# Performance work log

Hardware: AMD Instinct MI355X
Metric: run time of the kernel (lower is better)

The kernel has to match this reference:

```python
"""Hybrid diffusion / flow-matching backbone block over latent tokens with a context prefix.

Inputs:
  x      (BATCH, SEQ, D_MODEL)      noisy latent tokens, flattened grid of width GRID_W
  c      (BATCH, D_MODEL)           per-sample conditioning (timestep + pooled condition)
  ctx    (BATCH, CTX_LEN, D_MODEL)  context tokens (no grid, no position)
  c_ctx  (D_MODEL,)                 learned constant conditioning vector for context tokens
  per-layer weights stacked along a leading DEPTH axis, plus a final RMSNorm gain.
Output:
  latent stream (BATCH, SEQ, D_MODEL) after DEPTH layers and a final RMSNorm.

Each layer (shared by context and latent tokens):
  adaLN-modulated RMSNorm -> single combined q/k/v projection whose columns are split
  into two parallel head groups:
    A) differential attention (two softmax maps, difference weights values, learned
       lambda, per-head RMSNorm, 2-D axial rotary on latent q/k)
    B) 2-D neighbourhood attention over a clamped min(8,ROWS) x 16 grid window with a
       learned per-head 2-D relative position bias
  latent queries read their latent keys plus ALL context keys in one softmax; context
  queries read context keys only -> concatenation over head groups -> output projection
  -> gated residual; adaLN-modulated RMSNorm -> squared-ReLU MLP -> gated residual.
"""
import math
import jax, jax.numpy as jnp
from jax import lax

D_MODEL = 1024
BATCH = 32
SEQ = 2048
DEPTH = 1

GRID_W = 64
CTX_LEN = 256
HEAD_DIM = 64
MIX_WIDTH = D_MODEL
DIFF_WIDTH = MIX_WIDTH // 2
NA_WIDTH = MIX_WIDTH - DIFF_WIDTH
DIFF_HEADS = DIFF_WIDTH // (2 * HEAD_DIM)
NA_HEADS = NA_WIDTH // HEAD_DIM
NA_KH_MAX = 8
NA_KW = 16
D_FF = 4 * D_MODEL
ROPE_BASE = 10000.0
ROPE_FREQS = HEAD_DIM // 4
Q_BLOCK = 128
EPS = 1e-6
NEG_INF = -1e30


def rmsnorm(x, g):
    xf = x.astype(jnp.float32)
    y = xf * lax.rsqrt(jnp.mean(xf * xf, axis=-1, keepdims=True) + EPS)
    return (y * g.astype(jnp.float32)).astype(x.dtype)


def modulate(h, shift, scale):
    return h * (1.0 + scale) + shift


def adaln_chunks(cond, w_mod_l, b_mod_l):
    mod = jax.nn.silu(cond) @ w_mod_l + b_mod_l
    return jnp.split(mod, 6, axis=-1)


def squared_relu_mlp(h, w1, w2):
    return jnp.square(jax.nn.relu(h @ w1)) @ w2


def axial_rope_tables(rows, cols):
    inv = ROPE_BASE ** (-jnp.arange(ROPE_FREQS, dtype=jnp.float32) / ROPE_FREQS)
    ang = jnp.stack([rows, cols], axis=-1).astype(jnp.float32)[..., None] * inv
    return jnp.cos(ang), jnp.sin(ang)


def apply_axial_rope(x, cos, sin):
    shape = x.shape
    xr = x.reshape(shape[:-1] + (2, 2, ROPE_FREQS))
    bshape = (shape[1],) + (1,) * (x.ndim - 3) + (2, ROPE_FREQS)
    c = cos.reshape(bshape).astype(x.dtype)
    s = sin.reshape(bshape).astype(x.dtype)
    x1 = xr[..., 0, :]
    x2 = xr[..., 1, :]
    out = jnp.stack([x1 * c - x2 * s, x1 * s + x2 * c], axis=-2)
    return out.reshape(shape)


def unpack_q(q):
    B, L = q.shape[:2]
    q_d = q[..., :DIFF_WIDTH].reshape(B, L, DIFF_HEADS, 2, HEAD_DIM)
    q_n = q[..., DIFF_WIDTH:].reshape(B, L, NA_HEADS, HEAD_DIM)
    return q_d, q_n


def unpack_kv(kv):
    B, L = kv.shape[:2]
    k_d = kv[..., :DIFF_WIDTH].reshape(B, L, DIFF_HEADS, 2, HEAD_DIM)
    k_n = kv[..., DIFF_WIDTH:MIX_WIDTH].reshape(B, L, NA_HEADS, HEAD_DIM)
    v_d = kv[..., MIX_WIDTH:MIX_WIDTH + DIFF_WIDTH].reshape(B, L, DIFF_HEADS, 2 * HEAD_DIM)
    v_n = kv[..., MIX_WIDTH + DIFF_WIDTH:].reshape(B, L, NA_HEADS, HEAD_DIM)
    return k_d, k_n, v_d, v_n


def diff_lambda(lq1, lk1, lq2, lk2, lam_init):
    f = jnp.float32
    return (jnp.exp(jnp.sum(lq1.astype(f) * lk1.astype(f)))
            - jnp.exp(jnp.sum(lq2.astype(f) * lk2.astype(f))) + lam_init)


def diff_attend(qi, k, v, lam):
    s = jnp.einsum('bqhid,bkhid->bhiqk', qi, k).astype(jnp.float32) * HEAD_DIM ** -0.5
    p = jax.nn.softmax(s, axis=-1)
    a = p[:, :, 0] - lam * p[:, :, 1]
    return jnp.einsum('bhqk,bkhd->bqhd', a.astype(v.dtype), v)


def diff_head_norm(o, g, lam_init):
    return rmsnorm(o, g) * (1.0 - lam_init)


def diff_attention_latent(q, k, v, k_ctx, v_ctx, lam):
    B, S = q.shape[:2]
    keys = jnp.concatenate([k, k_ctx], axis=1)
    vals = jnp.concatenate([v, v_ctx], axis=1)
    nb = S // Q_BLOCK
    qb = jnp.moveaxis(q.reshape((B, nb, Q_BLOCK) + q.shape[2:]), 1, 0)
    o = lax.map(lambda qi: diff_attend(qi, keys, vals, lam), qb)
    return jnp.moveaxis(o, 0, 1).reshape(B, S, DIFF_HEADS, 2 * HEAD_DIM)


def softmax_attention(q, k, v):
    s = jnp.einsum('bqhd,bkhd->bhqk', q, k).astype(jnp.float32) * HEAD_DIM ** -0.5
    p = jax.nn.softmax(s, axis=-1)
    return jnp.einsum('bhqk,bkhd->bqhd', p.astype(v.dtype), v)


def neighbourhood_attention_latent(q, k, v, k_ctx, v_ctx, rpb):
    B, S, H, dh = q.shape
    rows = S // GRID_W
    kh = min(NA_KH_MAX, rows)
    qg = q.reshape(B, rows, GRID_W, H, dh)
    kg = k.reshape(B, rows, GRID_W, H, dh)
    vg = v.reshape(B, rows, GRID_W, H, dh)
    jq = jnp.arange(GRID_W)
    col_start = jnp.clip(jq - NA_KW // 2, 0, GRID_W - NA_KW)
    in_win = (jq[None, :] >= col_start[:, None]) & (jq[None, :] < col_start[:, None] + NA_KW)
    dc_idx = jnp.clip(jq[None, :] - jq[:, None] + NA_KW - 1, 0, 2 * NA_KW - 2)
    kr = jnp.arange(kh)
    scale = HEAD_DIM ** -0.5

    def row_block(r):
        start = jnp.clip(r - kh // 2, 0, rows - kh)
        q_r = lax.dynamic_index_in_dim(qg, r, axis=1, keepdims=False)
        k_s = lax.dynamic_slice_in_dim(kg, start, kh, axis=1)
        v_s = lax.dynamic_slice_in_dim(vg, start, kh, axis=1)
        s_lat = jnp.einsum('bqhd,bxkhd->bhqxk', q_r, k_s).astype(jnp.float32) * scale
        dr_idx = start + kr - r + NA_KH_MAX - 1
        bias = jnp.transpose(rpb[:, dr_idx][:, :, dc_idx], (0, 2, 1, 3))
        s_lat = jnp.where(in_win[:, None, :], s_lat + bias.astype(jnp.float32), NEG_INF)
        s_lat = s_lat.reshape(B, H, GRID_W, kh * GRID_W)
        s_ctx = jnp.einsum('bqhd,bchd->bhqc', q_r, k_ctx).astype(jnp.float32) * scale
        p = jax.nn.softmax(jnp.concatenate([s_lat, s_ctx], axis=-1), axis=-1).astype(v.dtype)
        n_lat = kh * GRID_W
        o = (jnp.einsum('bhqn,bnhd->bqhd', p[..., :n_lat], v_s.reshape(B, n_lat, H, dh))
             + jnp.einsum('bhqc,bchd->bqhd', p[..., n_lat:], v_ctx))
        return o

    o = lax.map(row_block, jnp.arange(rows))
    return jnp.moveaxis(o, 0, 1).reshape(B, S, H, dh)


def setup_inputs(seed: int = 0) -> dict:
    key = jax.random.key(seed)
    ks = jax.random.split(key, 19)

    def nrm(k, shape, s):
        return s * jax.random.normal(k, shape, jnp.float32)

    return {
        'x': nrm(ks[0], (BATCH, SEQ, D_MODEL), 1.0),
        'c': nrm(ks[1], (BATCH, D_MODEL), 1.0),
        'ctx': nrm(ks[2], (BATCH, CTX_LEN, D_MODEL), 1.0),
        'c_ctx': nrm(ks[3], (D_MODEL,), 1.0),
        'w_mod': nrm(ks[4], (DEPTH, D_MODEL, 6 * D_MODEL), 0.5 * D_MODEL ** -0.5),
        'b_mod': nrm(ks[5], (DEPTH, 6 * D_MODEL), 0.02),
        'norm1_g': 1.0 + nrm(ks[6], (DEPTH, D_MODEL), 0.02),
        'w_in': nrm(ks[7], (DEPTH, D_MODEL, 3 * MIX_WIDTH), D_MODEL ** -0.5),
        'lam_q1': nrm(ks[8], (DEPTH, HEAD_DIM), 0.1),
        'lam_k1': nrm(ks[9], (DEPTH, HEAD_DIM), 0.1),
        'lam_q2': nrm(ks[10], (DEPTH, HEAD_DIM), 0.1),
        'lam_k2': nrm(ks[11], (DEPTH, HEAD_DIM), 0.1),
        'diff_subln_g': 1.0 + nrm(ks[12], (DEPTH, 2 * HEAD_DIM), 0.02),
        'na_rpb': nrm(ks[13], (DEPTH, NA_HEADS, 2 * NA_KH_MAX - 1, 2 * NA_KW - 1), 0.1),
        'w_out': nrm(ks[14], (DEPTH, MIX_WIDTH, D_MODEL), MIX_WIDTH ** -0.5),
        'norm2_g': 1.0 + nrm(ks[15], (DEPTH, D_MODEL), 0.02),
        'w_fc1': nrm(ks[16], (DEPTH, D_MODEL, D_FF), D_MODEL ** -0.5),
        'w_fc2': nrm(ks[17], (DEPTH, D_FF, D_MODEL), D_FF ** -0.5),
        'final_g': 1.0 + nrm(ks[18], (D_MODEL,), 0.02),
    }


def reference(x, c, ctx, c_ctx, w_mod, b_mod, norm1_g, w_in, lam_q1, lam_k1, lam_q2, lam_k2,
              diff_subln_g, na_rpb, w_out, norm2_g, w_fc1, w_fc2, final_g):
    B, S, _ = x.shape
    pos = jnp.arange(S)
    cos, sin = axial_rope_tables(pos // GRID_W, pos % GRID_W)
    for l in range(DEPTH):
        lam_init = 0.8 - 0.6 * math.exp(-0.3 * l)
        lam = diff_lambda(lam_q1[l], lam_k1[l], lam_q2[l], lam_k2[l], lam_init)
        sh_a, sc_a, g_a, sh_m, sc_m, g_m = [m[:, None, :] for m in adaln_chunks(c, w_mod[l], b_mod[l])]
        csh_a, csc_a, cg_a, csh_m, csc_m, cg_m = adaln_chunks(c_ctx, w_mod[l], b_mod[l])

        h = modulate(rmsnorm(x, norm1_g[l]), sh_a, sc_a)
        hc = modulate(rmsnorm(ctx, norm1_g[l]), csh_a, csc_a)
        proj = h @ w_in[l]
        q_d, q_n = unpack_q(proj[..., :MIX_WIDTH])
        k_d, k_n, v_d, v_n = unpack_kv(proj[..., MIX_WIDTH:])
        kc_d, kc_n, vc_d, vc_n = unpack_kv(hc @ w_in[l, :, MIX_WIDTH:])
        q_d = apply_axial_rope(q_d, cos, sin)
        k_d = apply_axial_rope(k_d, cos, sin)
        o_d = diff_head_norm(diff_attention_latent(q_d, k_d, v_d, kc_d, vc_d, lam),
                             diff_subln_g[l], lam_init)
        o_n = neighbourhood_attention_latent(q_n, k_n, v_n, kc_n, vc_n, na_rpb[l])
        mixed = jnp.concatenate([o_d.reshape(B, S, DIFF_WIDTH), o_n.reshape(B, S, NA_WIDTH)], axis=-1)

        if l < DEPTH - 1:
            qc_d, qc_n = unpack_q(hc @ w_in[l, :, :MIX_WIDTH])
            oc_d = diff_head_norm(diff_attend(qc_d, kc_d, vc_d, lam), diff_subln_g[l], lam_init)
            oc_n = softmax_attention(qc_n, kc_n, vc_n)
            mixed_c = jnp.concatenate([oc_d.reshape(B, CTX_LEN, DIFF_WIDTH),
                                       oc_n.reshape(B, CTX_LEN, NA_WIDTH)], axis=-1)
            ctx = ctx + cg_a * (mixed_c @ w_out[l])
            hc2 = modulate(rmsnorm(ctx, norm2_g[l]), csh_m, csc_m)
            ctx = ctx + cg_m * squared_relu_mlp(hc2, w_fc1[l], w_fc2[l])

        x = x + g_a * (mixed @ w_out[l])
        h2 = modulate(rmsnorm(x, norm2_g[l]), sh_m, sc_m)
        x = x + g_m * squared_relu_mlp(h2, w_fc1[l], w_fc2[l])
    return rmsnorm(x, final_g)
```

## Files before the change

### kernel.hip

```cpp
#include <hip/hip_runtime.h>
#include <cstdio>
#include <cstdint>

typedef unsigned short bf16_t;
typedef float f32x4 __attribute__((ext_vector_type(4)));
typedef float f32x2 __attribute__((ext_vector_type(2)));
typedef unsigned u32x4 __attribute__((ext_vector_type(4)));
typedef unsigned u32x2 __attribute__((ext_vector_type(2)));
typedef __bf16 bf16x2_t __attribute__((ext_vector_type(2)));

constexpr int NB = 32, SEQ = 2048, DM = 1024, CTX = 256, FF = 4096, NQKV = 3072, NKVC = 2048;
constexpr int MLAT = NB * SEQ, MCTX = NB * CTX, MALL = MLAT + MCTX;
constexpr int MODN = 6 * DM;
constexpr float EPS = 1e-6f;
constexpr float LOG2E = 1.4426950408889634f;
constexpr float C2 = 0.125f * LOG2E;
constexpr float LAM_INIT = 0.2f;
constexpr float NEGBIG = -1e30f;

constexpr size_t MiB = 1u << 20;
constexpr size_t WS_CTL = 0;
constexpr size_t WS_MOD = 1 * MiB;
constexpr size_t WS_BIAS1 = 2 * MiB;
constexpr size_t WS_ROPE = 3 * MiB;
// ... 120 lines not shown
        else { xr = p.ctx + (size_t)(row - MLAT) * DM; mrow = mod + (size_t)32 * MODN; }
        f32x4 v[4]; float ss = 0.f;
#pragma unroll
        for (int j = 0; j < 4; ++j) { v[j] = *((const f32x4*)xr + lane + 64 * j); ss += (v[j].x * v[j].x + v[j].y * v[j].y) + (v[j].z * v[j].z + v[j].w * v[j].w); }
        const float rstd = rsqrtf(wave_sum(ss) * (1.0f / DM) + EPS);
#pragma unroll
        for (int j = 0; j < 4; ++j) {
            const int col = 4 * lane + 256 * j;
            const f32x4 g = *(const f32x4*)(p.norm1_g + col), sh = *(const f32x4*)(mrow + col), sc = *(const f32x4*)(mrow + DM + col);
            const f32x4 h = (v[j] * rstd) * g * (sc + 1.0f) + sh;
            u32x2 o; o.x = pk2(h.x, h.y); o.y = pk2(h.z, h.w);
            *(u32x2*)(A1 + (size_t)row * DM + col) = o;
        }
    }
}
__global__ __launch_bounds__(512) void k_prep_a(Params p) {
    __shared__ __attribute__((aligned(16))) float scr[8][2112];
    const int wid = threadIdx.x >> 6, lane = threadIdx.x & 63;
    phase_prep_a(p, scr[wid], blockIdx.x * 8 + wid, gridDim.x * 8, lane);
}
__global__ __launch_bounds__(512) void k_prep_b(Params p) {
    __shared__ __attribute__((aligned(16))) float scr[8][2112];
    const int wid = threadIdx.x >> 6, lane = threadIdx.x & 63;
    phase_prep_b(p, scr[wid], blockIdx.x * 8 + wid, gridDim.x * 8, lane);
}

struct E_QKV {
    static constexpr bool SSQ = false;
    bf16_t* qkv; bf16_t* kvc; const float* rope;
    struct Col {};
    __device__ __forceinline__ float rowval(int) const { return 0.f; }
    __device__ __forceinline__ Col col_prep(int, int) const { return Col{}; }
    __device__ __forceinline__ float epi8(int row, int col0, const Col&, const float (&a)[8], float) const {
        float v[8];
#pragma unroll
        for (int j = 0; j < 8; ++j) v[j] = a[j];
        if (row < MLAT) {
            const bool rope_cols = (col0 < 512) || (col0 >= 1024 && col0 < 1536);
            if (rope_cols) {
                const int s = row & (SEQ - 1), gr = s >> 6, gc = s & 63;
                const int i0 = (col0 & 63) >> 1, pos = (i0 >= 16) ? gc : gr, f0 = i0 & 15;
// ... 69 lines not shown
    __device__ __forceinline__ Col col_prep(int b, int col0) const { Col c; const float* m = mod + (size_t)b * MODN + 5 * DM + col0;
#pragma unroll
        for (int j = 0; j < 8; ++j) c.gm[j] = m[j];
        return c; }
    __device__ __forceinline__ float epi8(int row, int col0, const Col& c, const float (&a)[8], float) const {
        const size_t off = (size_t)row * DM + col0;
        const f32x4 x0 = *(const f32x4*)(xio + off), x4 = *(const f32x4*)(xio + off + 4);
        float v[8] = {x0.x, x0.y, x0.z, x0.w, x4.x, x4.y, x4.z, x4.w}; float ss = 0.f;
#pragma unroll
        for (int j = 0; j < 8; ++j) { v[j] += c.gm[j] * a[j]; ss += v[j] * v[j]; }
        *(f32x4*)(xio + off) = (f32x4){v[0], v[1], v[2], v[3]}; *(f32x4*)(xio + off + 4) = (f32x4){v[4], v[5], v[6], v[7]};
        return ss;
    }
};

namespace pg8 {
#define PG8_LAS __attribute__((address_space(3)))
typedef unsigned short bf16_t;
typedef short bf16x8 __attribute__((ext_vector_type(8)));
typedef float f32x4 __attribute__((ext_vector_type(4)));
typedef unsigned u32x4 __attribute__((ext_vector_type(4)));
constexpr int BM = 256, BK = 64, HALF = 128, HTB = HALF * BK * 2  , STAGE_BYTES = 8 * HTB, NXCD = 8, WGM = 8;

__host__ __device__ __forceinline__ int lds_byte(int r, int c) { const int st = (r >> 4) * 2 + (c >> 5), rr = r & 15, cc = c & 31, ob = rr * 64 + cc * 2; return st * 1024 + (ob ^ (((ob >> 9) & 1) << 5)); }
__host__ __device__ __forceinline__ void stage_rc(int b, int& R, int& C) { const int st = b / 1024, sb = b % 1024, swz = sb ^ (((sb >> 9) & 1) << 5); R = (st >> 1) * 16 + swz / 64; C = (st & 1) * 32 + (swz % 64) / 2; }
__host__ __device__ __forceinline__ int perm32(int rho) { const int n = rho >> 4, i = rho & 15; return 8 * (i >> 2) + 4 * n + (i & 3); }

struct Unit { int pm, pn; };
struct Gemm { const bf16_t* A; const bf16_t* Bt; int M, N, K; };

// ... 1 lines not shown
    int nM, nN, nwg, G, c;
    __host__ __device__ void init(int M, int N, int G_, int c_) { nM = M / BM; nN = N / BM; nwg = nM * nN; G = G_; c = c_; }
    __host__ __device__ bool next(int i, Unit& u) const {
        const long L = (long)i * G + c; if (L >= nwg) return false;
        int wgid = (int)L; { const int q = nwg / NXCD, r = nwg % NXCD, xcd = wgid % NXCD, off = wgid / NXCD; wgid = (xcd < r ? xcd * (q + 1) : r * (q + 1) + (xcd - r) * q) + off; }
        const int nig = WGM * nN, gid = wgid / nig, fm = gid * WGM, gsz = (nM - fm) < WGM ? (nM - fm) : WGM;
        u.pm = fm + ((wgid % nig) % gsz); u.pn = (wgid % nig) / gsz; return true;
    }
    __device__ __forceinline__ void a_ready(const Unit&) const {}
    __device__ __forceinline__ void done(const Unit&) const {}
};


template <class Epi, class Sched, bool ALIGN_EPI = false, bool SP2 = false>
__device__ __forceinline__ void gemm_phase(PG8_LAS unsigned char* lds, const Gemm g, const Sched& S, const Epi& E) {
    const int tid = threadIdx.x, wid = __builtin_amdgcn_readfirstlane(tid >> 6), lane = tid & 63, wr = wid >> 2, wc = wid & 3, fr = lane & 15, fq = lane >> 4;
    const int K = g.K, nt = K / BK;
    unsigned voffA[2], voffB[2];
#pragma unroll
    for (int i = 0; i < 2; ++i) { int R, C; stage_rc(tid * 16 + i * 8192, R, C); const int Rb = Epi::PERM ? ((R & ~31) + perm32(R & 31)) : R;
        voffA[i] = (unsigned)(R * K + C) * 2u; voffB[i] = (unsigned)(Rb * K + C) * 2u; }
    const size_t kstep = (size_t)(BK * 2);
    const size_t hstep = (size_t)HALF * K * 2;
    const size_t tstep = 2 * hstep;
    const unsigned ldsw = (unsigned)wid * 1024u;
    const int aoff = lds_byte(wr * 64 + fr, fq * 8), boff = lds_byte(wc * 32 + fr, fq * 8);
#define PG8_SA(b, h) (((b) * 2 + (h)) * HTB)
#define PG8_SB(b, h) ((4 + (b) * 2 + (h)) * HTB)
#define PG8_STAGE(bufoff, gbase, voff) do { _Pragma("unroll") for (int _i = 0; _i < 2; ++_i) \
        __builtin_amdgcn_global_load_lds((const unsigned*)((const char*)(gbase) + (voff)[_i]), (PG8_LAS unsigned*)(lds + (bufoff) + ldsw + _i * 8192), 16, 0, 0); } while (0)
#define PG8_LDA(dst, b, h) do { _Pragma("unroll") for (int m = 0; m < 4; ++m) _Pragma("unroll") for (int k = 0; k < 2; ++k) dst[m][k] = *(const PG8_LAS bf16x8*)(lds + PG8_SA(b, h) + aoff + m * 2048 + k * 1024); } while (0)
// ... 111 lines not shown
#pragma unroll
        for (int ai = 0; ai < 2; ++ai)
#pragma unroll
            for (int m = 0; m < 4; ++m) { rv[ai][m] = e.rowval(rowb + ai * 128 + m * 16); ss[ai][m] = 0.f; }
#pragma unroll
        for (int bj = 0; bj < 2; ++bj) {
            const int col0 = u.pn * 256 + bj * 128 + wc * 32 + 8 * fq;
            const typename E8::Col cc = e.col_prep(b, col0);
#pragma unroll
            for (int ai = 0; ai < 2; ++ai)
#pragma unroll
                for (int m = 0; m < 4; ++m) {
                    const pg8::f32x4 v0 = acc[ai][bj][m][0], v1 = acc[ai][bj][m][1];
                    const float a[8] = {v0[0], v0[1], v0[2], v0[3], v1[0], v1[1], v1[2], v1[3]};
                    ss[ai][m] += e.epi8(rowb + ai * 128 + m * 16, col0, cc, a, rv[ai][m]);
                }
        }
        if (E8::SSQ) {
#pragma unroll
            for (int ai = 0; ai < 2; ++ai)
#pragma unroll
                for (int m = 0; m < 4; ++m) { float s = ss[ai][m]; s += __shfl_xor(s, 16); s += __shfl_xor(s, 32);
                    if (fq == 0) ssq[(size_t)(rowb + ai * 128 + m * 16) * 16 + u.pn * 4 + wc] = s; }
        }
    }
};
struct QkvOrder {
    pg8::StaticOrder base; int G, c;
    __device__ __forceinline__ void init(int G_, int c_) { base.init(MLAT, NQKV, G_, c_); G = G_; c = c_; }
    __device__ __forceinline__ bool next(int i, pg8::Unit& u) const {
// ... 22 lines not shown
__device__ __forceinline__ void phase_fc1(const Params& p, LAS unsigned char* lds) {
    unsigned char* ws = p.ws;
    pg8::Gemm g{(const bf16_t*)(ws + WS_A2), (const bf16_t*)(ws + WS_W1), MLAT, FF, DM};
    pg8::StaticOrder S; S.init(MLAT, FF, (int)gridDim.x, (int)blockIdx.x);
    EpiWrap<E_FC1> E{{(const float*)(ws + WS_SSQ1), (const float*)(ws + WS_BIAS1), (bf16_t*)(ws + WS_HID)}, nullptr};
    pg8::gemm_phase<EpiWrap<E_FC1>, pg8::StaticOrder, true, true>(lds, g, S, E);
}
__device__ __forceinline__ void phase_fc2(const Params& p, LAS unsigned char* lds) {
    unsigned char* ws = p.ws;
    pg8::Gemm g{(const bf16_t*)(ws + WS_HID), (const bf16_t*)(ws + WS_W2), MLAT, DM, FF};
    pg8::StaticOrder S; S.init(MLAT, DM, (int)gridDim.x, (int)blockIdx.x);
    EpiWrap<E_FC2> E{{p.out, (const float*)(ws + WS_MOD)}, (float*)(ws + WS_SSQ2)};
    pg8::gemm_phase<EpiWrap<E_FC2>, pg8::StaticOrder, true, true>(lds, g, S, E);
}
constexpr int LDS_BYTES = 147456;
template <int PH> __global__ __launch_bounds__(512, 2) void k_gemm_fast(Params p) {
    extern __shared__ __attribute__((aligned(16))) unsigned char lds[];
    LAS unsigned char* l3 = (LAS unsigned char*)lds;
    if (PH == 1) phase_qkv(p, l3);
    if (PH == 3) phase_outproj(p, l3);
    if (PH == 4) phase_fc1(p, l3);
    if (PH == 5) phase_fc2(p, l3);
}


namespace att {
typedef short bf16x8 __attribute__((ext_vector_type(8)));
typedef short s16x4 __attribute__((ext_vector_type(4)));
typedef short v4i16_t __attribute__((ext_vector_type(4)));
typedef float f32x16 __attribute__((ext_vector_type(16)));
constexpr int RING_BUF = 32768;
constexpr int OFF_STAGE = 0;
constexpr int OFF_WSF = 135168;
constexpr int OFF_RPB = 137216;
constexpr float THR = 8.0f;
__device__ __forceinline__ int crow(int r, int hi) { return (r & 3) + 8 * (r >> 2) + 4 * hi; }
__device__ __forceinline__ s16x4 vtr(LAS const unsigned char* p) { return __builtin_bit_cast(s16x4, __builtin_amdgcn_ds_read_tr16_b64_v4i16((LAS v4i16_t*)p)); }
struct TileSrc { const bf16_t* k; const bf16_t* v; int pitch; };
template <int NP> struct Stage { u32x4 kreg[NP], vreg[NP]; };
// ... 48 lines not shown
            const s16x4 lo = vtr(vl + c * 4096 + s * 1024), hv = vtr(vl + c * 4096 + s * 1024 + 512);
            const bf16x8 vf = {lo[0], lo[1], lo[2], lo[3], hv[0], hv[1], hv[2], hv[3]};
            st.o[c] = __builtin_amdgcn_mfma_f32_32x32x16_bf16(__builtin_bit_cast(bf16x8, pw[s]), vf, st.o[c], 0, 0, 0);
        }
}
template <int NC> __device__ __forceinline__ void state_init(WaveState<NC>& st, const bf16_t* qrow) {
#pragma unroll
    for (int d0 = 0; d0 < 4; ++d0) st.qr[d0] = *(const bf16x8*)(qrow + 16 * d0);
#pragma unroll
    for (int c = 0; c < NC; ++c)
#pragma unroll
        for (int r = 0; r < 16; ++r) st.o[c][r] = 0.f;
    st.m = NEGBIG; st.l = 0.f;
}

__device__ __forceinline__ void diff_unit(const Params& p, LAS unsigned char* lds, int b, int h, int qb, float lam) {
    const int tid = threadIdx.x, lane = tid & 63, r32 = lane & 31, hi = lane >> 5, wid = __builtin_amdgcn_readfirstlane(tid >> 6), rg = wid & 3, map = wid >> 2;
    const bf16_t* qkv = (const bf16_t*)(p.ws + WS_QKV); const bf16_t* kvc = (const bf16_t*)(p.ws + WS_KVC); bf16_t* mix = (bf16_t*)(p.ws + WS_MIX);
    LAS float* wsf = (LAS float*)(lds + OFF_WSF) + wid * 64;
    const int lanebase = (4 * hi + ((lane & 15) >> 2)) * 64 + ((lane >> 4) & 1) * 32 + (lane & 3) * 8;
    WaveState<4> st;
    state_init<4>(st, qkv + (size_t)(b * SEQ + qb * 128 + rg * 32 + r32) * NQKV + 128 * h + 64 * map + 8 * hi);
    auto tile_src = [&](int t) -> TileSrc {
        if (t < 32) { const bf16_t* base = qkv + (size_t)(b * SEQ + t * 64) * NQKV; return TileSrc{base + 1024 + 128 * h, base + 2048 + 128 * h, NQKV}; }
        const bf16_t* base = kvc + (size_t)(b * CTX + (t - 32) * 64) * NKVC; return TileSrc{base + 128 * h, base + 1024 + 128 * h, NKVC}; };
    Stage<2> sg;
    stage_load<2>(sg, tile_src(0), tid); stage_write<2>(sg, lds, tid);
    __syncthreads();
    for (int t = 0; t < 36; ++t) {
        LAS unsigned char* cur = lds + (t & 1) * RING_BUF;
        if (t + 1 < 36) stage_load<2>(sg, tile_src(t + 1), tid);
        f32x16 p0, p1;
// ... 17 lines not shown
#pragma unroll
        for (int i = 0; i < 8; ++i) { const f32x4 a = *(LAS const f32x4*)(stg + row * 132 + part * 32 + 4 * i), bb = *(LAS const f32x4*)(stg + (128 + row) * 132 + part * 32 + 4 * i);
#pragma unroll
            for (int e = 0; e < 4; ++e) { const float v = a[e] - lam * bb[e]; o[4 * i + e] = v; ss += v * v; } }
        ss += __shfl_xor(ss, 1); ss += __shfl_xor(ss, 2);
        const float rstd = rsqrtf(ss * (1.0f / 128.0f) + EPS) * (1.0f - LAM_INIT);
        bf16_t* dst = mix + (size_t)(b * SEQ + qb * 128 + row) * DM + 128 * h + part * 32;
#pragma unroll
        for (int i = 0; i < 4; ++i) { const f32x4 g0 = *(const f32x4*)(p.subln_g + part * 32 + 8 * i), g1 = *(const f32x4*)(p.subln_g + part * 32 + 8 * i + 4);
            u32x4 w; w.x = pk2(o[8 * i] * rstd * g0.x, o[8 * i + 1] * rstd * g0.y); w.y = pk2(o[8 * i + 2] * rstd * g0.z, o[8 * i + 3] * rstd * g0.w);
            w.z = pk2(o[8 * i + 4] * rstd * g1.x, o[8 * i + 5] * rstd * g1.y); w.w = pk2(o[8 * i + 6] * rstd * g1.z, o[8 * i + 7] * rstd * g1.w);
            *(u32x4*)(dst + 8 * i) = w; }
        __syncthreads();
    }
}
__device__ __forceinline__ void na_unit(const Params& p, LAS unsigned char* lds, int b, int hh, int rg4) {
    const int tid = threadIdx.x, lane = tid & 63, r32 = lane & 31, hi = lane >> 5, wid = __builtin_amdgcn_readfirstlane(tid >> 6);
    const bf16_t* qkv = (const bf16_t*)(p.ws + WS_QKV); const bf16_t* kvc = (const bf16_t*)(p.ws + WS_KVC); bf16_t* mix = (bf16_t*)(p.ws + WS_MIX);
    LAS float* wsf = (LAS float*)(lds + OFF_WSF) + wid * 64;
    LAS float* rpbL = (LAS float*)(lds + OFF_RPB);
    const int lanebase = (4 * hi + ((lane & 15) >> 2)) * 64 + ((lane >> 4) & 1) * 32 + (lane & 3) * 8;
    const int gr = 4 * rg4 + (wid >> 1), chh = wid & 1, jq = 32 * chh + r32;
    const int start = min(max(gr - 4, 0), 24), cs = min(max(jq - 8, 0), 48);
    const int kr_lo = min(max(4 * rg4 - 4, 0), 24), kr_hi = min(max(4 * rg4 - 1, 0), 24) + 7, nlat = kr_hi - kr_lo + 1, nt = nlat + 4;
    if (tid < 465) rpbL[tid] = p.rpb[hh * 465 + tid] * LOG2E;
    WaveState<2> st;
    state_init<2>(st, qkv + (size_t)(b * SEQ + gr * 64 + jq) * NQKV + 512 + 64 * hh + 8 * hi);
    auto tile_src = [&](int t) -> TileSrc {
        if (t < nlat) { const bf16_t* base = qkv + (size_t)(b * SEQ + (kr_lo + t) * 64) * NQKV; return TileSrc{base + 1536 + 64 * hh, base + 2560 + 64 * hh, NQKV}; }
        const bf16_t* base = kvc + (size_t)(b * CTX + (t - nlat) * 64) * NKVC; return TileSrc{base + 512 + 64 * hh, base + 1536 + 64 * hh, NKVC}; };
    Stage<1> sg;
    stage_load<1>(sg, tile_src(0), tid); stage_write<1>(sg, lds, tid);
// ... 32 lines not shown
#pragma unroll
            for (int c = 0; c < 2; ++c) stg[crow(r, hi) * 68 + 32 * c + r32] = st.o[c][r] * inv; }
        const int row = lane >> 1, half = lane & 1;
        bf16_t* dst = mix + (size_t)(b * SEQ + gr * 64 + 32 * chh + row) * DM + 512 + 64 * hh + half * 32;
#pragma unroll
        for (int i = 0; i < 4; ++i) { const f32x4 a = *(LAS const f32x4*)(stg + row * 68 + half * 32 + 8 * i), c4 = *(LAS const f32x4*)(stg + row * 68 + half * 32 + 8 * i + 4);
            u32x4 w; w.x = pk2(a.x, a.y); w.y = pk2(a.z, a.w); w.z = pk2(c4.x, c4.y); w.w = pk2(c4.z, c4.w);
            *(u32x4*)(dst + 8 * i) = w; }
        __syncthreads();
    }
}
}
__device__ __forceinline__ void phase_attn(const Params& p, LAS unsigned char* lds) {
    const int G = (int)gridDim.x, bx = (int)blockIdx.x, vcu = (G % 8 == 0) ? (bx % 8) * (G / 8) + bx / 8 : bx;
    const float lam = *(const float*)(p.ws + WS_LAM);
    for (int u = vcu; u < 2048; u += G) att::diff_unit(p, lds, u >> 6, (u >> 4) & 3, u & 15, lam);
    for (int u = vcu; u < 2048; u += G) att::na_unit(p, lds, u >> 6, (u >> 3) & 7, u & 7);
}
__global__ __launch_bounds__(512, 2) void k_attn_fast(Params p) {
    extern __shared__ __attribute__((aligned(16))) unsigned char lds[];
    phase_attn(p, (LAS unsigned char*)lds);
}

template <class E8>
__global__ __launch_bounds__(256) void k_gemm_slow(const bf16_t* __restrict__ A, const bf16_t* __restrict__ Bt, int M, int N, int K, int ctx_skip_cols, E8 e) {
    const int col0 = (blockIdx.x * 32 + (threadIdx.x & 31)) * 8;
    const int row0 = (blockIdx.y * 8 + (threadIdx.x >> 5)) * 4;
    if (row0 >= M || col0 >= N) return;
    if (row0 >= MLAT && col0 < ctx_skip_cols) return;
    float acc[4][8];
#pragma unroll
    for (int r = 0; r < 4; ++r)
#pragma unroll
        for (int j = 0; j < 8; ++j) acc[r][j] = 0.f;
    for (int k = 0; k < K; k += 8) {
        u32x4 av[4], bv[8];
#pragma unroll
        for (int r = 0; r < 4; ++r) av[r] = *(const u32x4*)(A + (size_t)(row0 + r) * K + k);
#pragma unroll
        for (int j = 0; j < 8; ++j) bv[j] = *(const u32x4*)(Bt + (size_t)(col0 + j) * K + k);
#pragma unroll
        for (int r = 0; r < 4; ++r)
#pragma unroll
            for (int j = 0; j < 8; ++j) {
                acc[r][j] += bf_lo(av[r].x) * bf_lo(bv[j].x) + bf_hi(av[r].x) * bf_hi(bv[j].x) + bf_lo(av[r].y) * bf_lo(bv[j].y) + bf_hi(av[r].y) * bf_hi(bv[j].y)
                           + bf_lo(av[r].z) * bf_lo(bv[j].z) + bf_hi(av[r].z) * bf_hi(bv[j].z) + bf_lo(av[r].w) * bf_lo(bv[j].w) + bf_hi(av[r].w) * bf_hi(bv[j].w);
            }
    }
    const int b = (row0 < MLAT) ? (row0 >> 11) : 0;
    const typename E8::Col cc = e.col_prep(b, col0);
#pragma unroll
    for (int r = 0; r < 4; ++r) { const float rv = e.rowval(row0 + r); (void)e.epi8(row0 + r, col0, cc, acc[r], rv); }
}
__global__ __launch_bounds__(512) void k_ssq_slow(const float* __restrict__ xin, float* __restrict__ ssq) {
    const int lane = threadIdx.x & 63, row = blockIdx.x * 8 + (threadIdx.x >> 6);
    float ss = 0.f;
#pragma unroll
    for (int j = 0; j < 4; ++j) { const f32x4 v = *((const f32x4*)(xin + (size_t)row * DM) + lane + 64 * j); ss += (v.x * v.x + v.y * v.y) + (v.z * v.z + v.w * v.w); }
    ss = wave_sum(ss);
    if (lane < 16) ssq[(size_t)row * 16 + lane] = (lane == 0) ? ss : 0.f;
}
__device__ __forceinline__ void phase_final(const Params& p, int gw, int NGW, int lane) {
    const float* ssq2 = (const float*)(p.ws + WS_SSQ2);
    for (int row = gw; row < MLAT; row += NGW) {
        const float sv = (lane < 16) ? ssq2[(size_t)row * 16 + lane] : 0.f;
        const float rstd = rsqrtf(wave_sum(sv) * (1.0f / DM) + EPS);
        float* o = p.out + (size_t)row * DM;
#pragma unroll
        for (int j = 0; j < 4; ++j) { const int col = 4 * lane + 256 * j; const f32x4 v = *(const f32x4*)(o + col), g = *(const f32x4*)(p.final_g + col); *(f32x4*)(o + col) = v * rstd * g; }
    }
}
__global__ __launch_bounds__(512) void k_final(Params p) { phase_final(p, blockIdx.x * 8 + (threadIdx.x >> 6), gridDim.x * 8, threadIdx.x & 63); }

__global__ __launch_bounds__(512) void k_attn_slow(Params p) {
    __shared__ float sq[8][128];
    const int wid = threadIdx.x >> 6, lane = threadIdx.x & 63;
    const long gwl = (long)blockIdx.x * 8 + wid;
    const int slot = (int)(gwl % 12), tok = (int)(gwl / 12), b = tok >> 11, s = tok & (SEQ - 1);
    const bf16_t* qkv = (const bf16_t*)(p.ws + WS_QKV); const bf16_t* kvc = (const bf16_t*)(p.ws + WS_KVC); bf16_t* mix = (bf16_t*)(p.ws + WS_MIX);
    float* q = sq[wid];
    if (slot < 4) {
        const int h = slot;
        const bf16_t* qrow = qkv + (size_t)tok * NQKV + 128 * h;
        q[lane] = bf2f(qrow[lane]); q[64 + lane] = bf2f(qrow[64 + lane]);
        float m0 = NEGBIG, m1 = NEGBIG, l0 = 0.f, l1 = 0.f, o0a = 0.f, o0b = 0.f, o1a = 0.f, o1b = 0.f;
        for (int t = 0; t < 36; ++t) {
            const bf16_t* krow; const bf16_t* vbase; int vpitch;
            if (t < 32) { krow = qkv + (size_t)(b * SEQ + t * 64 + lane) * NQKV + 1024 + 128 * h; vbase = qkv + (size_t)(b * SEQ + t * 64) * NQKV + 2048 + 128 * h; vpitch = NQKV; }
            else { krow = kvc + (size_t)(b * CTX + (t - 32) * 64 + lane) * NKVC + 128 * h; vbase = kvc + (size_t)(b * CTX + (t - 32) * 64) * NKVC + 1024 + 128 * h; vpitch = NKVC; }
            float s0 = 0.f, s1 = 0.f;
#pragma unroll
            for (int d = 0; d < 64; d += 8) {
                const u32x4 k0 = *(const u32x4*)(krow + d), k1 = *(const u32x4*)(krow + 64 + d);
                const f32x4 qa = *(const f32x4*)(q + d), qb = *(const f32x4*)(q + d + 4), qc = *(const f32x4*)(q + 64 + d), qd = *(const f32x4*)(q + 64 + d + 4);
                s0 += qa.x * bf_lo(k0.x) + qa.y * bf_hi(k0.x) + qa.z * bf_lo(k0.y) + qa.w * bf_hi(k0.y) + qb.x * bf_lo(k0.z) + qb.y * bf_hi(k0.z) + qb.z * bf_lo(k0.w) + qb.w * bf_hi(k0.w);
                s1 += qc.x * bf_lo(k1.x) + qc.y * bf_hi(k1.x) + qc.z * bf_lo(k1.y) + qc.w * bf_hi(k1.y) + qd.x * bf_lo(k1.z) + qd.y * bf_hi(k1.z) + qd.z * bf_lo(k1.w) + qd.w * bf_hi(k1.w);
            }
            const float n0 = fmaxf(m0, wave_max(s0)), n1 = fmaxf(m1, wave_max(s1));
            const float a0 = exp2f(m0 - n0), a1 = exp2f(m1 - n1), p0 = exp2f(s0 - n0), p1 = exp2f(s1 - n1);
            l0 = l0 * a0 + wave_sum(p0); l1 = l1 * a1 + wave_sum(p1); m0 = n0; m1 = n1;
            o0a *= a0; o0b *= a0; o1a *= a1; o1b *= a1;
            for (int j = 0; j < 64; ++j) {
                const float pj0 = __shfl(p0, j), pj1 = __shfl(p1, j);
                const unsigned vv = *(const unsigned*)(vbase + (size_t)j * vpitch + 2 * lane);
                const float va = bf_lo(vv), vb = bf_hi(vv);
                o0a += pj0 * va; o0b += pj0 * vb; o1a += pj1 * va; o1b += pj1 * vb;
            }
        }
        const float lam = *(const float*)(p.ws + WS_LAM);
        const float oa = o0a / l0 - lam * (o1a / l1), ob = o0b / l0 - lam * (o1b / l1);
        const float rstd = rsqrtf(wave_sum(oa * oa + ob * ob) * (1.0f / 128.0f) + EPS);
        const float ya = oa * rstd * p.subln_g[2 * lane] * (1.0f - LAM_INIT), yb = ob * rstd * p.subln_g[2 * lane + 1] * (1.0f - LAM_INIT);
        *(unsigned*)(mix + (size_t)tok * DM + 128 * h + 2 * lane) = pk2(ya, yb);
    } else {
        const int hh = slot - 4;
        const bf16_t* qrow = qkv + (size_t)tok * NQKV + 512 + 64 * hh;
        q[lane] = bf2f(qrow[lane]);
        const int gr = s >> 6, jq = s & 63;
        const int start = min(max(gr - 4, 0), 24), cs = min(max(jq - 8, 0), 48);
        float m = NEGBIG, l = 0.f, o = 0.f;
        for (int t = 0; t < 6; ++t) {
            const bf16_t* krow; float bias = 0.f;
            if (t < 2) { const int idx = t * 64 + lane, kr = start + (idx >> 4), jk = cs + (idx & 15);
                krow = qkv + (size_t)(b * SEQ + kr * 64 + jk) * NQKV + 1536 + 64 * hh;
                bias = p.rpb[(hh * 15 + (kr - gr + 7)) * 31 + (jk - jq + 15)] * LOG2E; }
            else krow = kvc + (size_t)(b * CTX + (t - 2) * 64 + lane) * NKVC + 512 + 64 * hh;
            float sc = 0.f;
#pragma unroll
            for (int d = 0; d < 64; d += 8) {
                const u32x4 k0 = *(const u32x4*)(krow + d);
                const f32x4 qa = *(const f32x4*)(q + d), qb = *(const f32x4*)(q + d + 4);
                sc += qa.x * bf_lo(k0.x) + qa.y * bf_hi(k0.x) + qa.z * bf_lo(k0.y) + qa.w * bf_hi(k0.y) + qb.x * bf_lo(k0.z) + qb.y * bf_hi(k0.z) + qb.z * bf_lo(k0.w) + qb.w * bf_hi(k0.w);
            }
            sc += bias;
            const float n = fmaxf(m, wave_max(sc)), a = exp2f(m - n), pp = exp2f(sc - n);
            l = l * a + wave_sum(pp); m = n; o *= a;
            for (int j = 0; j < 64; ++j) {
                const float pj = __shfl(pp, j);
                const bf16_t* vrow;
                if (t < 2) { const int idx = t * 64 + j, kr = start + (idx >> 4), jk = cs + (idx & 15); vrow = qkv + (size_t)(b * SEQ + kr * 64 + jk) * NQKV + 2560 + 64 * hh; }
                else vrow = kvc + (size_t)(b * CTX + (t - 2) * 64 + j) * NKVC + 1536 + 64 * hh;
                o += pj * bf2f(vrow[lane]);
            }
        }
        const float y = o / l;
        const float yn = __shfl_down(y, 1);
        if ((lane & 1) == 0) *(unsigned*)(mix + (size_t)tok * DM + 512 + 64 * hh + lane) = pk2(y, yn);
    }
}

extern "C" void kernel_launch(void* const* d_in, const int* in_sizes, int n_in, void* d_out, int out_size, void* d_ws, size_t ws_size, hipStream_t stream) {
    if (n_in != 19 || in_sizes[0] != MLAT * DM || out_size != MLAT * DM || ws_size < WS_END) {
        fprintf(stderr, "kernel_launch: unexpected shapes: n_in %d in0 %d out %d ws %zu (need %zu)\n", n_in, n_in > 0 ? in_sizes[0] : -1, out_size, ws_size, (size_t)WS_END);
        return;
    }
    Params p{};
    const float** pf = (const float**)&p;
    for (int i = 0; i < 19; ++i) pf[i] = (const float*)d_in[i];
    p.out = (float*)d_out; p.ws = (unsigned char*)d_ws;
    unsigned char* ws = p.ws;
    (void)hipMemsetAsync(ws, 0, WS_ZERO_BYTES, stream);
    hipLaunchKernelGGL(k_prep_a, dim3(256), dim3(512), 0, stream, p);
    hipLaunchKernelGGL(k_prep_b, dim3(256), dim3(512), 0, stream, p);
    static bool attr_done = false;
    if (!attr_done) {
        (void)hipFuncSetAttribute((const void*)k_gemm_fast<1>, hipFuncAttributeMaxDynamicSharedMemorySize, LDS_BYTES);
        (void)hipFuncSetAttribute((const void*)k_gemm_fast<3>, hipFuncAttributeMaxDynamicSharedMemorySize, LDS_BYTES);
        (void)hipFuncSetAttribute((const void*)k_gemm_fast<4>, hipFuncAttributeMaxDynamicSharedMemorySize, LDS_BYTES);
        (void)hipFuncSetAttribute((const void*)k_gemm_fast<5>, hipFuncAttributeMaxDynamicSharedMemorySize, LDS_BYTES);
        (void)hipFuncSetAttribute((const void*)k_attn_fast, hipFuncAttributeMaxDynamicSharedMemorySize, LDS_BYTES);
        attr_done = true;
    }
    hipLaunchKernelGGL(k_gemm_fast<1>, dim3(256), dim3(512), LDS_BYTES, stream, p);
    hipLaunchKernelGGL(k_attn_fast, dim3(256), dim3(512), LDS_BYTES, stream, p);
    hipLaunchKernelGGL(k_gemm_fast<3>, dim3(256), dim3(512), LDS_BYTES, stream, p);
    hipLaunchKernelGGL(k_gemm_fast<4>, dim3(256), dim3(512), LDS_BYTES, stream, p);
    hipLaunchKernelGGL(k_gemm_fast<5>, dim3(256), dim3(512), LDS_BYTES, stream, p);
    hipLaunchKernelGGL(k_final, dim3(2048), dim3(512), 0, stream, p);
}
```

Before: 2.913 ms.

## Fuse all phases into one cooperative persistent kernel with grid syncs

Replaces the sequence of separate prep, GEMM, attention and final launches with a single cooperative kernel that runs each phase in turn, separated by grid-wide barriers. Kernel parameters are reloaded per phase from the kernarg segment, and opaque thread-id tricks limit register hoisting across phases. The intent is to remove launch gaps and tail effects between kernels. In exchange the grid is one block per CU rather than 256 blocks, which may cut occupancy for the GEMM and attention phases, and the grid barriers add their own cost.

Measured after the change: 3.083 ms. +5.9%, slower.

```diff
diff --git a/kernel.hip b/kernel.hip
--- a/kernel.hip
+++ b/kernel.hip
@@ -1,7 +1,9 @@
 #include <hip/hip_runtime.h>
+#include <hip/hip_cooperative_groups.h>
 #include <cstdio>
 #include <cstdint>
 
+namespace cg = cooperative_groups;
 typedef unsigned short bf16_t;
 typedef float f32x4 __attribute__((ext_vector_type(4)));
 typedef float f32x2 __attribute__((ext_vector_type(2)));
@@ -158,17 +160,6 @@
         }
     }
 }
-__global__ __launch_bounds__(512) void k_prep_a(Params p) {
-    __shared__ __attribute__((aligned(16))) float scr[8][2112];
-    const int wid = threadIdx.x >> 6, lane = threadIdx.x & 63;
-    phase_prep_a(p, scr[wid], blockIdx.x * 8 + wid, gridDim.x * 8, lane);
-}
-__global__ __launch_bounds__(512) void k_prep_b(Params p) {
-    __shared__ __attribute__((aligned(16))) float scr[8][2112];
-    const int wid = threadIdx.x >> 6, lane = threadIdx.x & 63;
-    phase_prep_b(p, scr[wid], blockIdx.x * 8 + wid, gridDim.x * 8, lane);
-}
-
 struct E_QKV {
     static constexpr bool SSQ = false;
     bf16_t* qkv; bf16_t* kvc; const float* rope;
@@ -268,6 +259,7 @@
     }
 };
 
+__device__ __forceinline__ int opaque_tid() { int t = threadIdx.x; asm volatile("" : "+v"(t)); return t; }
 namespace pg8 {
 #define PG8_LAS __attribute__((address_space(3)))
 typedef unsigned short bf16_t;
@@ -299,7 +291,7 @@
 
 template <class Epi, class Sched, bool ALIGN_EPI = false, bool SP2 = false>
 __device__ __forceinline__ void gemm_phase(PG8_LAS unsigned char* lds, const Gemm g, const Sched& S, const Epi& E) {
-    const int tid = threadIdx.x, wid = __builtin_amdgcn_readfirstlane(tid >> 6), lane = tid & 63, wr = wid >> 2, wc = wid & 3, fr = lane & 15, fq = lane >> 4;
+    const int tid = opaque_tid(), wid = __builtin_amdgcn_readfirstlane(tid >> 6), lane = tid & 63, wr = wid >> 2, wc = wid & 3, fr = lane & 15, fq = lane >> 4;
     const int K = g.K, nt = K / BK;
     unsigned voffA[2], voffB[2];
 #pragma unroll
@@ -441,6 +433,7 @@
                     const pg8::f32x4 v0 = acc[ai][bj][m][0], v1 = acc[ai][bj][m][1];
                     const float a[8] = {v0[0], v0[1], v0[2], v0[3], v1[0], v1[1], v1[2], v1[3]};
                     ss[ai][m] += e.epi8(rowb + ai * 128 + m * 16, col0, cc, a, rv[ai][m]);
+                    if (m & 1) asm volatile("" ::: "memory");
                 }
         }
         if (E8::SSQ) {
@@ -493,15 +486,6 @@
     pg8::gemm_phase<EpiWrap<E_FC2>, pg8::StaticOrder, true, true>(lds, g, S, E);
 }
 constexpr int LDS_BYTES = 147456;
-template <int PH> __global__ __launch_bounds__(512, 2) void k_gemm_fast(Params p) {
-    extern __shared__ __attribute__((aligned(16))) unsigned char lds[];
-    LAS unsigned char* l3 = (LAS unsigned char*)lds;
-    if (PH == 1) phase_qkv(p, l3);
-    if (PH == 3) phase_outproj(p, l3);
-    if (PH == 4) phase_fc1(p, l3);
-    if (PH == 5) phase_fc2(p, l3);
-}
-
 
 namespace att {
 typedef short bf16x8 __attribute__((ext_vector_type(8)));
@@ -580,8 +564,8 @@
     st.m = NEGBIG; st.l = 0.f;
 }
 
-__device__ __forceinline__ void diff_unit(const Params& p, LAS unsigned char* lds, int b, int h, int qb, float lam) {
-    const int tid = threadIdx.x, lane = tid & 63, r32 = lane & 31, hi = lane >> 5, wid = __builtin_amdgcn_readfirstlane(tid >> 6), rg = wid & 3, map = wid >> 2;
+__device__ __forceinline__ void diff_unit(const Params& p, LAS unsigned char* lds, const int tid, int b, int h, int qb, float lam) {
+    const int lane = tid & 63, r32 = lane & 31, hi = lane >> 5, wid = __builtin_amdgcn_readfirstlane(tid >> 6), rg = wid & 3, map = wid >> 2;
     const bf16_t* qkv = (const bf16_t*)(p.ws + WS_QKV); const bf16_t* kvc = (const bf16_t*)(p.ws + WS_KVC); bf16_t* mix = (bf16_t*)(p.ws + WS_MIX);
     LAS float* wsf = (LAS float*)(lds + OFF_WSF) + wid * 64;
     const int lanebase = (4 * hi + ((lane & 15) >> 2)) * 64 + ((lane >> 4) & 1) * 32 + (lane & 3) * 8;
@@ -629,8 +613,8 @@
         __syncthreads();
     }
 }
-__device__ __forceinline__ void na_unit(const Params& p, LAS unsigned char* lds, int b, int hh, int rg4) {
-    const int tid = threadIdx.x, lane = tid & 63, r32 = lane & 31, hi = lane >> 5, wid = __builtin_amdgcn_readfirstlane(tid >> 6);
+__device__ __forceinline__ void na_unit(const Params& p, LAS unsigned char* lds, const int tid, int b, int hh, int rg4) {
+    const int lane = tid & 63, r32 = lane & 31, hi = lane >> 5, wid = __builtin_amdgcn_readfirstlane(tid >> 6);
     const bf16_t* qkv = (const bf16_t*)(p.ws + WS_QKV); const bf16_t* kvc = (const bf16_t*)(p.ws + WS_KVC); bf16_t* mix = (bf16_t*)(p.ws + WS_MIX);
     LAS float* wsf = (LAS float*)(lds + OFF_WSF) + wid * 64;
     LAS float* rpbL = (LAS float*)(lds + OFF_RPB);
@@ -693,52 +677,11 @@
 __device__ __forceinline__ void phase_attn(const Params& p, LAS unsigned char* lds) {
     const int G = (int)gridDim.x, bx = (int)blockIdx.x, vcu = (G % 8 == 0) ? (bx % 8) * (G / 8) + bx / 8 : bx;
     const float lam = *(const float*)(p.ws + WS_LAM);
-    for (int u = vcu; u < 2048; u += G) att::diff_unit(p, lds, u >> 6, (u >> 4) & 3, u & 15, lam);
-    for (int u = vcu; u < 2048; u += G) att::na_unit(p, lds, u >> 6, (u >> 3) & 7, u & 7);
-}
-__global__ __launch_bounds__(512, 2) void k_attn_fast(Params p) {
-    extern __shared__ __attribute__((aligned(16))) unsigned char lds[];
-    phase_attn(p, (LAS unsigned char*)lds);
-}
-
-template <class E8>
-__global__ __launch_bounds__(256) void k_gemm_slow(const bf16_t* __restrict__ A, const bf16_t* __restrict__ Bt, int M, int N, int K, int ctx_skip_cols, E8 e) {
-    const int col0 = (blockIdx.x * 32 + (threadIdx.x & 31)) * 8;
-    const int row0 = (blockIdx.y * 8 + (threadIdx.x >> 5)) * 4;
-    if (row0 >= M || col0 >= N) return;
-    if (row0 >= MLAT && col0 < ctx_skip_cols) return;
-    float acc[4][8];
-#pragma unroll
-    for (int r = 0; r < 4; ++r)
-#pragma unroll
-        for (int j = 0; j < 8; ++j) acc[r][j] = 0.f;
-    for (int k = 0; k < K; k += 8) {
-        u32x4 av[4], bv[8];
-#pragma unroll
-        for (int r = 0; r < 4; ++r) av[r] = *(const u32x4*)(A + (size_t)(row0 + r) * K + k);
-#pragma unroll
-        for (int j = 0; j < 8; ++j) bv[j] = *(const u32x4*)(Bt + (size_t)(col0 + j) * K + k);
-#pragma unroll
-        for (int r = 0; r < 4; ++r)
-#pragma unroll
-            for (int j = 0; j < 8; ++j) {
-                acc[r][j] += bf_lo(av[r].x) * bf_lo(bv[j].x) + bf_hi(av[r].x) * bf_hi(bv[j].x) + bf_lo(av[r].y) * bf_lo(bv[j].y) + bf_hi(av[r].y) * bf_hi(bv[j].y)
-                           + bf_lo(av[r].z) * bf_lo(bv[j].z) + bf_hi(av[r].z) * bf_hi(bv[j].z) + bf_lo(av[r].w) * bf_lo(bv[j].w) + bf_hi(av[r].w) * bf_hi(bv[j].w);
-            }
-    }
-    const int b = (row0 < MLAT) ? (row0 >> 11) : 0;
-    const typename E8::Col cc = e.col_prep(b, col0);
-#pragma unroll
-    for (int r = 0; r < 4; ++r) { const float rv = e.rowval(row0 + r); (void)e.epi8(row0 + r, col0, cc, acc[r], rv); }
-}
-__global__ __launch_bounds__(512) void k_ssq_slow(const float* __restrict__ xin, float* __restrict__ ssq) {
-    const int lane = threadIdx.x & 63, row = blockIdx.x * 8 + (threadIdx.x >> 6);
-    float ss = 0.f;
-#pragma unroll
-    for (int j = 0; j < 4; ++j) { const f32x4 v = *((const f32x4*)(xin + (size_t)row * DM) + lane + 64 * j); ss += (v.x * v.x + v.y * v.y) + (v.z * v.z + v.w * v.w); }
-    ss = wave_sum(ss);
-    if (lane < 16) ssq[(size_t)row * 16 + lane] = (lane == 0) ? ss : 0.f;
-}
+    const int tid = opaque_tid();
+    for (int u = vcu; u < 2048; u += G) att::diff_unit(p, lds, tid, u >> 6, (u >> 4) & 3, u & 15, lam);
+    for (int u = vcu; u < 2048; u += G) att::na_unit(p, lds, tid, u >> 6, (u >> 3) & 7, u & 7);
+}
+
 __device__ __forceinline__ void phase_final(const Params& p, int gw, int NGW, int lane) {
     const float* ssq2 = (const float*)(p.ws + WS_SSQ2);
     for (int row = gw; row < MLAT; row += NGW) {
@@ -749,83 +692,37 @@
         for (int j = 0; j < 4; ++j) { const int col = 4 * lane + 256 * j; const f32x4 v = *(const f32x4*)(o + col), g = *(const f32x4*)(p.final_g + col); *(f32x4*)(o + col) = v * rstd * g; }
     }
 }
-__global__ __launch_bounds__(512) void k_final(Params p) { phase_final(p, blockIdx.x * 8 + (threadIdx.x >> 6), gridDim.x * 8, threadIdx.x & 63); }
-
-__global__ __launch_bounds__(512) void k_attn_slow(Params p) {
-    __shared__ float sq[8][128];
-    const int wid = threadIdx.x >> 6, lane = threadIdx.x & 63;
-    const long gwl = (long)blockIdx.x * 8 + wid;
-    const int slot = (int)(gwl % 12), tok = (int)(gwl / 12), b = tok >> 11, s = tok & (SEQ - 1);
-    const bf16_t* qkv = (const bf16_t*)(p.ws + WS_QKV); const bf16_t* kvc = (const bf16_t*)(p.ws + WS_KVC); bf16_t* mix = (bf16_t*)(p.ws + WS_MIX);
-    float* q = sq[wid];
-    if (slot < 4) {
-        const int h = slot;
-        const bf16_t* qrow = qkv + (size_t)tok * NQKV + 128 * h;
-        q[lane] = bf2f(qrow[lane]); q[64 + lane] = bf2f(qrow[64 + lane]);
-        float m0 = NEGBIG, m1 = NEGBIG, l0 = 0.f, l1 = 0.f, o0a = 0.f, o0b = 0.f, o1a = 0.f, o1b = 0.f;
-        for (int t = 0; t < 36; ++t) {
-            const bf16_t* krow; const bf16_t* vbase; int vpitch;
-            if (t < 32) { krow = qkv + (size_t)(b * SEQ + t * 64 + lane) * NQKV + 1024 + 128 * h; vbase = qkv + (size_t)(b * SEQ + t * 64) * NQKV + 2048 + 128 * h; vpitch = NQKV; }
-            else { krow = kvc + (size_t)(b * CTX + (t - 32) * 64 + lane) * NKVC + 128 * h; vbase = kvc + (size_t)(b * CTX + (t - 32) * 64) * NKVC + 1024 + 128 * h; vpitch = NKVC; }
-            float s0 = 0.f, s1 = 0.f;
-#pragma unroll
-            for (int d = 0; d < 64; d += 8) {
-                const u32x4 k0 = *(const u32x4*)(krow + d), k1 = *(const u32x4*)(krow + 64 + d);
-                const f32x4 qa = *(const f32x4*)(q + d), qb = *(const f32x4*)(q + d + 4), qc = *(const f32x4*)(q + 64 + d), qd = *(const f32x4*)(q + 64 + d + 4);
-                s0 += qa.x * bf_lo(k0.x) + qa.y * bf_hi(k0.x) + qa.z * bf_lo(k0.y) + qa.w * bf_hi(k0.y) + qb.x * bf_lo(k0.z) + qb.y * bf_hi(k0.z) + qb.z * bf_lo(k0.w) + qb.w * bf_hi(k0.w);
-                s1 += qc.x * bf_lo(k1.x) + qc.y * bf_hi(k1.x) + qc.z * bf_lo(k1.y) + qc.w * bf_hi(k1.y) + qd.x * bf_lo(k1.z) + qd.y * bf_hi(k1.z) + qd.z * bf_lo(k1.w) + qd.w * bf_hi(k1.w);
-            }
-            const float n0 = fmaxf(m0, wave_max(s0)), n1 = fmaxf(m1, wave_max(s1));
-            const float a0 = exp2f(m0 - n0), a1 = exp2f(m1 - n1), p0 = exp2f(s0 - n0), p1 = exp2f(s1 - n1);
-            l0 = l0 * a0 + wave_sum(p0); l1 = l1 * a1 + wave_sum(p1); m0 = n0; m1 = n1;
-            o0a *= a0; o0b *= a0; o1a *= a1; o1b *= a1;
-            for (int j = 0; j < 64; ++j) {
-                const float pj0 = __shfl(p0, j), pj1 = __shfl(p1, j);
-                const unsigned vv = *(const unsigned*)(vbase + (size_t)j * vpitch + 2 * lane);
-                const float va = bf_lo(vv), vb = bf_hi(vv);
-                o0a += pj0 * va; o0b += pj0 * vb; o1a += pj1 * va; o1b += pj1 * vb;
-            }
-        }
-        const float lam = *(const float*)(p.ws + WS_LAM);
-        const float oa = o0a / l0 - lam * (o1a / l1), ob = o0b / l0 - lam * (o1b / l1);
-        const float rstd = rsqrtf(wave_sum(oa * oa + ob * ob) * (1.0f / 128.0f) + EPS);
-        const float ya = oa * rstd * p.subln_g[2 * lane] * (1.0f - LAM_INIT), yb = ob * rstd * p.subln_g[2 * lane + 1] * (1.0f - LAM_INIT);
-        *(unsigned*)(mix + (size_t)tok * DM + 128 * h + 2 * lane) = pk2(ya, yb);
-    } else {
-        const int hh = slot - 4;
-        const bf16_t* qrow = qkv + (size_t)tok * NQKV + 512 + 64 * hh;
-        q[lane] = bf2f(qrow[lane]);
-        const int gr = s >> 6, jq = s & 63;
-        const int start = min(max(gr - 4, 0), 24), cs = min(max(jq - 8, 0), 48);
-        float m = NEGBIG, l = 0.f, o = 0.f;
-        for (int t = 0; t < 6; ++t) {
-            const bf16_t* krow; float bias = 0.f;
-            if (t < 2) { const int idx = t * 64 + lane, kr = start + (idx >> 4), jk = cs + (idx & 15);
-                krow = qkv + (size_t)(b * SEQ + kr * 64 + jk) * NQKV + 1536 + 64 * hh;
-                bias = p.rpb[(hh * 15 + (kr - gr + 7)) * 31 + (jk - jq + 15)] * LOG2E; }
-            else krow = kvc + (size_t)(b * CTX + (t - 2) * 64 + lane) * NKVC + 512 + 64 * hh;
-            float sc = 0.f;
-#pragma unroll
-            for (int d = 0; d < 64; d += 8) {
-                const u32x4 k0 = *(const u32x4*)(krow + d);
-                const f32x4 qa = *(const f32x4*)(q + d), qb = *(const f32x4*)(q + d + 4);
-                sc += qa.x * bf_lo(k0.x) + qa.y * bf_hi(k0.x) + qa.z * bf_lo(k0.y) + qa.w * bf_hi(k0.y) + qb.x * bf_lo(k0.z) + qb.y * bf_hi(k0.z) + qb.z * bf_lo(k0.w) + qb.w * bf_hi(k0.w);
-            }
-            sc += bias;
-            const float n = fmaxf(m, wave_max(sc)), a = exp2f(m - n), pp = exp2f(sc - n);
-            l = l * a + wave_sum(pp); m = n; o *= a;
-            for (int j = 0; j < 64; ++j) {
-                const float pj = __shfl(pp, j);
-                const bf16_t* vrow;
-                if (t < 2) { const int idx = t * 64 + j, kr = start + (idx >> 4), jk = cs + (idx & 15); vrow = qkv + (size_t)(b * SEQ + kr * 64 + jk) * NQKV + 2560 + 64 * hh; }
-                else vrow = kvc + (size_t)(b * CTX + (t - 2) * 64 + j) * NKVC + 1536 + 64 * hh;
-                o += pj * bf2f(vrow[lane]);
-            }
-        }
-        const float y = o / l;
-        const float yn = __shfl_down(y, 1);
-        if ((lane & 1) == 0) *(unsigned*)(mix + (size_t)tok * DM + 512 + 64 * hh + lane) = pk2(y, yn);
-    }
+
+#ifndef PHASE_MASK
+#define PHASE_MASK 255
+#endif
+typedef const Params __attribute__((address_space(4))) CParams;
+__device__ __forceinline__ Params kparams() {
+#if defined(__HIP_DEVICE_COMPILE__)
+    CParams* k = (CParams*)__builtin_amdgcn_kernarg_segment_ptr(); asm volatile("" : "+s"(k)); return *k;
+#else
+    return Params{};
+#endif
+}
+#define PH_IDS const int tid_ = opaque_tid(), wid = tid_ >> 6, lane = tid_ & 63, gw = blockIdx.x * 8 + wid, NGW = gridDim.x * 8
+__global__ __launch_bounds__(512, 2) void k_mega(Params p_unused) {
+    extern __shared__ __attribute__((aligned(16))) unsigned char lds[];
+    cg::grid_group grid = cg::this_grid();
+    if (PHASE_MASK & 1) { const Params p = kparams(); PH_IDS; phase_prep_a(p, (float*)lds + wid * 2112, gw, NGW, lane); }
+    grid.sync();
+    if (PHASE_MASK & 2) { const Params p = kparams(); PH_IDS; phase_prep_b(p, (float*)lds + wid * 2112, gw, NGW, lane); }
+    grid.sync();
+    if (PHASE_MASK & 4) { const Params p = kparams(); phase_qkv(p, (LAS unsigned char*)lds); }
+    grid.sync();
+    if (PHASE_MASK & 8) { const Params p = kparams(); phase_attn(p, (LAS unsigned char*)lds); }
+    grid.sync();
+    if (PHASE_MASK & 16) { const Params p = kparams(); phase_outproj(p, (LAS unsigned char*)lds); }
+    grid.sync();
+    if (PHASE_MASK & 32) { const Params p = kparams(); phase_fc1(p, (LAS unsigned char*)lds); }
+    grid.sync();
+    if (PHASE_MASK & 64) { const Params p = kparams(); phase_fc2(p, (LAS unsigned char*)lds); }
+    grid.sync();
+    if (PHASE_MASK & 128) { const Params p = kparams(); PH_IDS; phase_final(p, gw, NGW, lane); }
 }
 
 extern "C" void kernel_launch(void* const* d_in, const int* in_sizes, int n_in, void* d_out, int out_size, void* d_ws, size_t ws_size, hipStream_t stream) {
@@ -838,22 +735,19 @@
     for (int i = 0; i < 19; ++i) pf[i] = (const float*)d_in[i];
     p.out = (float*)d_out; p.ws = (unsigned char*)d_ws;
     unsigned char* ws = p.ws;
+    static int grid_blocks = 0;
+    if (grid_blocks == 0) {
+        int dev = 0, cus = 0, per_cu = 0;
+        (void)hipGetDevice(&dev);
+        (void)hipDeviceGetAttribute(&cus, hipDeviceAttributeMultiprocessorCount, dev);
+        (void)hipFuncSetAttribute((const void*)k_mega, hipFuncAttributeMaxDynamicSharedMemorySize, LDS_BYTES);
+        (void)hipOccupancyMaxActiveBlocksPerMultiprocessor(&per_cu, (const void*)k_mega, 512, LDS_BYTES);
+        if (per_cu < 1) { fprintf(stderr, "kernel_launch: occupancy query reports %d blocks per CU\n", per_cu); per_cu = 1; }
+        grid_blocks = cus;
+        (void)hipGetLastError();
+    }
     (void)hipMemsetAsync(ws, 0, WS_ZERO_BYTES, stream);
-    hipLaunchKernelGGL(k_prep_a, dim3(256), dim3(512), 0, stream, p);
-    hipLaunchKernelGGL(k_prep_b, dim3(256), dim3(512), 0, stream, p);
-    static bool attr_done = false;
-    if (!attr_done) {
-        (void)hipFuncSetAttribute((const void*)k_gemm_fast<1>, hipFuncAttributeMaxDynamicSharedMemorySize, LDS_BYTES);
-        (void)hipFuncSetAttribute((const void*)k_gemm_fast<3>, hipFuncAttributeMaxDynamicSharedMemorySize, LDS_BYTES);
-        (void)hipFuncSetAttribute((const void*)k_gemm_fast<4>, hipFuncAttributeMaxDynamicSharedMemorySize, LDS_BYTES);
-        (void)hipFuncSetAttribute((const void*)k_gemm_fast<5>, hipFuncAttributeMaxDynamicSharedMemorySize, LDS_BYTES);
-        (void)hipFuncSetAttribute((const void*)k_attn_fast, hipFuncAttributeMaxDynamicSharedMemorySize, LDS_BYTES);
-        attr_done = true;
-    }
-    hipLaunchKernelGGL(k_gemm_fast<1>, dim3(256), dim3(512), LDS_BYTES, stream, p);
-    hipLaunchKernelGGL(k_attn_fast, dim3(256), dim3(512), LDS_BYTES, stream, p);
-    hipLaunchKernelGGL(k_gemm_fast<3>, dim3(256), dim3(512), LDS_BYTES, stream, p);
-    hipLaunchKernelGGL(k_gemm_fast<4>, dim3(256), dim3(512), LDS_BYTES, stream, p);
-    hipLaunchKernelGGL(k_gemm_fast<5>, dim3(256), dim3(512), LDS_BYTES, stream, p);
-    hipLaunchKernelGGL(k_final, dim3(2048), dim3(512), 0, stream, p);
-}
+    void* args[] = {&p};
+    hipError_t e = hipLaunchCooperativeKernel((const void*)k_mega, dim3(grid_blocks), dim3(512), args, LDS_BYTES, stream);
+    if (e != hipSuccess) fprintf(stderr, "kernel_launch: cooperative launch failed: %s (grid %d)\n", hipGetErrorString(e), grid_blocks);
+}
```
